# Kernel tuning notes

Hardware: AMD Instinct MI355X
Metric: run time of the kernel (lower is better)

Reference implementation:

```python
"""Hybrid streaming encoder step, YOCO-style dual path.

Layers 0..N_A-1: RMSNorm -> multi-scale retention (RetNet, chunkwise-recurrent, per-token causal) -> residual,
                 RMSNorm -> SwiGLU -> residual.
After layer N_A-1 the residual stream is RMSNorm-ed once and projected to ONE shared K/V (grouped, 4 kv heads)
and per-head log-forget values log f = log_sigmoid(w_f.x + b_f).
Layers N_A..DEPTH-1: RMSNorm -> query proj -> forgetting attention (FoX) over the shared K/V with logit bias
                 F[t]-F[s] (F = cumsum log f), per-token causal, 128-query blocks -> residual; RMSNorm -> SwiGLU -> residual.
Final RMSNorm.

Inputs:
  x_prompt   (BATCH, SEQ, D_MODEL)        first SEQ frames of BATCH new streams (positions 0..SEQ-1)
  x_sample   (DEC_BATCH, DEC_SEQ, D_MODEL) next frames of running streams (positions PAST_LEN..)
  state_ret  (N_A, DEC_BATCH, RET_HEADS, RET_DK, RET_DV)   retention state per A layer
  cache_k    (DEC_BATCH, PAST_LEN, FOX_KV_HEADS, FOX_HD)   shared keys
  cache_v    (DEC_BATCH, PAST_LEN, FOX_KV_HEADS, FOX_HD)   shared values
  cache_logf (DEC_BATCH, PAST_LEN, FOX_HEADS)              shared per-row log-forget values
  then weights.
Output tuple:
  (y_prompt (BATCH,SEQ,D), y_sample (DEC_BATCH,DEC_SEQ,D),
   ret_state_prompt (N_A,BATCH,H,DK,DV), k_prompt (BATCH,SEQ,KVH,HD), v_prompt (BATCH,SEQ,KVH,HD),
   logf_prompt (BATCH,SEQ,FOX_HEADS),
   ret_state_sample (N_A,DEC_BATCH,H,DK,DV), k_sample (DEC_BATCH,DEC_SEQ,KVH,HD), v_sample (DEC_BATCH,DEC_SEQ,KVH,HD),
   logf_sample (DEC_BATCH,DEC_SEQ,FOX_HEADS))
"""
import jax, jax.numpy as jnp
from jax import lax

D_MODEL = 2048
BATCH = 4
SEQ = 8192
DEPTH = 2
DEC_BATCH = 8
DEC_SEQ = 32
PAST_LEN = 1024

CHUNK = 64
N_A = DEPTH // 2
N_B = DEPTH - N_A
RET_HEADS = 8
RET_DK = D_MODEL // RET_HEADS
RET_DV = 2 * D_MODEL // RET_HEADS
RET_QK = RET_HEADS * RET_DK
RET_V = RET_HEADS * RET_DV
ROPE_BASE = 10000.0
FOX_HEADS = 16
FOX_HD = D_MODEL // FOX_HEADS
FOX_KV_HEADS = 4
FOX_GROUP = FOX_HEADS // FOX_KV_HEADS
Q_BLOCK = 128
D_FF = -(-8 * D_MODEL // (3 * 256)) * 256
NORM_EPS = 1e-6
GN_EPS = 1e-5


F32 = jnp.float32


def _rmsnorm(x, g):
    x32 = x.astype(F32)
    y = x32 * lax.rsqrt(jnp.mean(x32 * x32, axis=-1, keepdims=True) + NORM_EPS)
    return (y * g.astype(F32)).astype(x.dtype)


def _swiglu(xn, wg, wu, wd):
    return (jax.nn.silu(xn @ wg) * (xn @ wu)) @ wd


def _rope(x, pos):
    half = x.shape[-1] // 2
    inv = ROPE_BASE ** (-jnp.arange(half, dtype=F32) / half)
    ang = pos.astype(F32)[:, None] * inv[None, :]
    cos = jnp.cos(ang)[None, :, None, :]
    sin = jnp.sin(ang)[None, :, None, :]
    x1, x2 = x[..., :half], x[..., half:]
    return jnp.concatenate([x1 * cos - x2 * sin, x1 * sin + x2 * cos], axis=-1)


def _log_gamma():
    return jnp.log(1.0 - jnp.exp2(-5.0 - jnp.arange(RET_HEADS, dtype=F32)))


def _ret_chunk(S, q, k, v, lg):
    c = q.shape[1]
    idx = jnp.arange(c, dtype=F32)
    diff = idx[:, None] - idx[None, :]
    dmask = jnp.where(diff >= 0, jnp.exp(lg[:, None, None] * jnp.maximum(diff, 0.0)), 0.0)
    scores = jnp.einsum('blhd,bmhd->bhlm', q, k) * dmask[None]
    inner = jnp.einsum('bhlm,bmhe->blhe', scores, v)
    cross = jnp.einsum('blhd,bhde->blhe', q, S) * jnp.exp(lg[None, :] * (idx[:, None] + 1.0))[None, :, :, None]
    kw = jnp.exp(lg[None, :] * (c - 1.0 - idx)[:, None])
    S_new = jnp.exp(lg * c)[None, :, None, None] * S + jnp.einsum('blhd,blhe->bhde', k * kw[None, :, :, None], v)
    return S_new, inner + cross


def _retention(xn, S0, pos, w_in, w_o):
    B, L, _ = xn.shape
    proj = xn @ w_in
    q, k, v, g = jnp.split(proj, [RET_QK, 2 * RET_QK, 2 * RET_QK + RET_V], axis=-1)
    q = _rope(q.reshape(B, L, RET_HEADS, RET_DK).astype(F32), pos)
    k = _rope(k.reshape(B, L, RET_HEADS, RET_DK).astype(F32), pos) * (RET_DK ** -0.5)
    v = v.reshape(B, L, RET_HEADS, RET_DV).astype(F32)
    c = min(CHUNK, L)
    n = L // c
    def to_chunks(t):
        return t.reshape(B, n, c, *t.shape[2:]).swapaxes(0, 1)
    lg = _log_gamma()
    S_fin, o = lax.scan(lambda S, xs: _ret_chunk(S, xs[0], xs[1], xs[2], lg), S0.astype(F32),
                        (to_chunks(q), to_chunks(k), to_chunks(v)))
    o = o.swapaxes(0, 1).reshape(B, L, RET_HEADS, RET_DV)
    mu = jnp.mean(o, axis=-1, keepdims=True)
    var = jnp.mean(jnp.square(o - mu), axis=-1, keepdims=True)
    o = (o - mu) * lax.rsqrt(var + GN_EPS)
    o = o.reshape(B, L, RET_V) * jax.nn.silu(g.astype(F32))
    return o.astype(xn.dtype) @ w_o, S_fin


def _shared_kv(h, norm_kv, w_k, w_v, w_f, b_f):
    B, L, _ = h.shape
    hn = _rmsnorm(h, norm_kv)
    k = (hn @ w_k).reshape(B, L, FOX_KV_HEADS, FOX_HD)
    v = (hn @ w_v).reshape(B, L, FOX_KV_HEADS, FOX_HD)
    logf = jax.nn.log_sigmoid((hn @ w_f).astype(F32) + b_f.astype(F32))
    return k, v, logf


def _fox_block(q, fq, qpos, k, v, fk, kpos):
    s = jnp.einsum('bqkgd,bskd->bkgqs', q, k).astype(F32) * (FOX_HD ** -0.5)
    s = s + jnp.transpose(fq, (0, 2, 3, 1))[..., None] - jnp.transpose(fk, (0, 2, 3, 1))[..., None, :]
    mask = kpos[None, :] <= qpos[:, None]
    p = jax.nn.softmax(jnp.where(mask, s, -jnp.inf), axis=-1)
    return jnp.einsum('bkgqs,bskd->bqkgd', p.astype(v.dtype), v)


def _fox(xn, k, v, F, q_start, w_q, w_o):
    B, Lq, _ = xn.shape
    Lk = k.shape[1]
    q = (xn @ w_q).reshape(B, Lq, FOX_KV_HEADS, FOX_GROUP, FOX_HD)
    Fk = F.reshape(B, Lk, FOX_KV_HEADS, FOX_GROUP)
    Fq = Fk[:, q_start:]
    kpos = jnp.arange(Lk)
    qpos = q_start + jnp.arange(Lq)
    qblk = min(Q_BLOCK, Lq)
    nb = Lq // qblk
    def blocks(t):
        return t.reshape(B, nb, qblk, *t.shape[2:]).swapaxes(0, 1)
    o = lax.map(lambda a: _fox_block(a[0], a[1], a[2], k, v, Fk, kpos),
                (blocks(q), blocks(Fq), qpos.reshape(nb, qblk)))
    o = o.swapaxes(0, 1).reshape(B, Lq, FOX_HEADS * FOX_HD)
    return o @ w_o


def setup_inputs(seed: int = 0) -> dict:
    key = jax.random.key(seed)
    ks = jax.random.split(key, 24)
    def w(k, shape, fan_in):
        return jax.random.normal(k, shape, F32) * (fan_in ** -0.5)
    def gain(k, shape):
        return 1.0 + 0.02 * jax.random.normal(k, shape, F32)
    return {
        'x_prompt': jax.random.normal(ks[0], (BATCH, SEQ, D_MODEL), F32),
        'x_sample': jax.random.normal(ks[1], (DEC_BATCH, DEC_SEQ, D_MODEL), F32),
        'state_ret': 0.5 * jax.random.normal(ks[2], (N_A, DEC_BATCH, RET_HEADS, RET_DK, RET_DV), F32),
        'cache_k': jax.random.normal(ks[3], (DEC_BATCH, PAST_LEN, FOX_KV_HEADS, FOX_HD), F32),
        'cache_v': jax.random.normal(ks[4], (DEC_BATCH, PAST_LEN, FOX_KV_HEADS, FOX_HD), F32),
        'cache_logf': jax.nn.log_sigmoid(4.0 + jax.random.normal(ks[5], (DEC_BATCH, PAST_LEN, FOX_HEADS), F32)),
        'norm_mix': gain(ks[6], (DEPTH, D_MODEL)),
        'norm_ffn': gain(ks[7], (DEPTH, D_MODEL)),
        'norm_kv': gain(ks[8], (D_MODEL,)),
        'norm_final': gain(ks[9], (D_MODEL,)),
        'w_ret_in': w(ks[10], (N_A, D_MODEL, 2 * RET_QK + 2 * RET_V), D_MODEL),
        'w_ret_o': w(ks[11], (N_A, RET_V, D_MODEL), RET_V),
        'w_kv_k': w(ks[12], (D_MODEL, FOX_KV_HEADS * FOX_HD), D_MODEL),
        'w_kv_v': w(ks[13], (D_MODEL, FOX_KV_HEADS * FOX_HD), D_MODEL),
        'w_kv_f': w(ks[14], (D_MODEL, FOX_HEADS), D_MODEL),
        'b_kv_f': jnp.linspace(1.0, 6.0, FOX_HEADS, dtype=F32) + 0.1 * jax.random.normal(ks[15], (FOX_HEADS,), F32),
        'w_fox_q': w(ks[16], (N_B, D_MODEL, FOX_HEADS * FOX_HD), D_MODEL),
        'w_fox_o': w(ks[17], (N_B, FOX_HEADS * FOX_HD, D_MODEL), FOX_HEADS * FOX_HD),
        'w_ffn_gate': w(ks[18], (DEPTH, D_MODEL, D_FF), D_MODEL),
        'w_ffn_up': w(ks[19], (DEPTH, D_MODEL, D_FF), D_MODEL),
        'w_ffn_down': w(ks[20], (DEPTH, D_FF, D_MODEL), D_FF),
    }


def reference(x_prompt, x_sample, state_ret, cache_k, cache_v, cache_logf, norm_mix, norm_ffn, norm_kv,
              norm_final, w_ret_in, w_ret_o, w_kv_k, w_kv_v, w_kv_f, b_kv_f, w_fox_q, w_fox_o,
              w_ffn_gate, w_ffn_up, w_ffn_down):
    Bp, Lp, _ = x_prompt.shape
    Ls = x_sample.shape[1]
    past = cache_k.shape[1]
    pos_p = jnp.arange(Lp)
    pos_s = past + jnp.arange(Ls)
    hp, hs = x_prompt, x_sample
    S_p_list, S_s_list = [], []
    for layer in range(DEPTH):
        if layer < N_A:
            S0p = jnp.zeros((Bp, RET_HEADS, RET_DK, RET_DV), F32)
            yp, Sp = _retention(_rmsnorm(hp, norm_mix[layer]), S0p, pos_p, w_ret_in[layer], w_ret_o[layer])
            ys, Ss = _retention(_rmsnorm(hs, norm_mix[layer]), state_ret[layer], pos_s, w_ret_in[layer], w_ret_o[layer])
            S_p_list.append(Sp)
            S_s_list.append(Ss)
        else:
            if layer == N_A:
                k_p, v_p, lf_p = _shared_kv(hp, norm_kv, w_kv_k, w_kv_v, w_kv_f, b_kv_f)
                k_s, v_s, lf_s = _shared_kv(hs, norm_kv, w_kv_k, w_kv_v, w_kv_f, b_kv_f)
                F_p = jnp.cumsum(lf_p, axis=1)
                k_all = jnp.concatenate([cache_k.astype(k_s.dtype), k_s], axis=1)
                v_all = jnp.concatenate([cache_v.astype(v_s.dtype), v_s], axis=1)
                F_s = jnp.cumsum(jnp.concatenate([cache_logf.astype(F32), lf_s], axis=1), axis=1)
            j = layer - N_A
            yp = _fox(_rmsnorm(hp, norm_mix[layer]), k_p, v_p, F_p, 0, w_fox_q[j], w_fox_o[j])
            ys = _fox(_rmsnorm(hs, norm_mix[layer]), k_all, v_all, F_s, past, w_fox_q[j], w_fox_o[j])
        hp = hp + yp
        hs = hs + ys
        hp = hp + _swiglu(_rmsnorm(hp, norm_ffn[layer]), w_ffn_gate[layer], w_ffn_up[layer], w_ffn_down[layer])
        hs = hs + _swiglu(_rmsnorm(hs, norm_ffn[layer]), w_ffn_gate[layer], w_ffn_up[layer], w_ffn_down[layer])
    y_prompt = _rmsnorm(hp, norm_final)
    y_sample = _rmsnorm(hs, norm_final)
    ret_state_prompt = jnp.stack(S_p_list, axis=0)
    ret_state_sample = jnp.stack(S_s_list, axis=0)
    return (y_prompt, y_sample, ret_state_prompt, k_p, v_p, lf_p, ret_state_sample, k_s, v_s, lf_s)
```

## Files before the change

kernel.hip:

```cpp
#include <hip/hip_runtime.h>
#include <hip/hip_cooperative_groups.h>
#include <cstdio>
#include <cstdint>
namespace cg = cooperative_groups;
__device__ __forceinline__ int opaque_tid() { int t = threadIdx.x; asm volatile("" : "+v"(t)); return t; }
namespace pg8 {
#define PG8_LAS __attribute__((address_space(3)))
typedef unsigned short bf16_t;
typedef short bf16x8 __attribute__((ext_vector_type(8)));
typedef float f32x4 __attribute__((ext_vector_type(4)));
typedef unsigned u32x4 __attribute__((ext_vector_type(4)));
constexpr int BM = 256, BK = 64, HALF = 128, HTB = HALF * BK * 2  , STAGE_BYTES = 8 * HTB, NXCD = 8, WGM = 8;

__host__ __device__ __forceinline__ int lds_byte(int r, int c) { const int st = (r >> 4) * 2 + (c >> 5), rr = r & 15, cc = c & 31, ob = rr * 64 + cc * 2; return st * 1024 + (ob ^ (((ob >> 9) & 1) << 5)); }
__host__ __device__ __forceinline__ void stage_rc(int b, int& R, int& C) { const int st = b / 1024, sb = b % 1024, swz = sb ^ (((sb >> 9) & 1) << 5); R = (st >> 1) * 16 + swz / 64; C = (st & 1) * 32 + (swz % 64) / 2; }
__host__ __device__ __forceinline__ int perm32(int rho) { const int n = rho >> 4, i = rho & 15; return 8 * (i >> 2) + 4 * n + (i & 3); }

struct Unit { int pm, pn; };
struct Gemm { const bf16_t* A; const bf16_t* Bt; int M, N, K, lda; };

struct StaticOrder {
    int nM, nN, nwg, G, c;
    __host__ __device__ void init(int M, int N, int G_, int c_) { nM = M / BM; nN = N / BM; nwg = nM * nN; G = G_; c = c_; }
    __host__ __device__ bool next(int i, Unit& u) const {
// ... 485 lines not shown
    if constexpr (F32) {
#pragma unroll
        for (int e = 8; e < 16; ++e) S.tq[e] = *(const f32x4*)QROW(e); SBAR(); }
#undef QROW
    pv_tile<0, SK>(o, vb0, pa0, pa1, pa2, pa3, ACT(even ? NT - 2 : NT - 1));
    if (even) { MASKT(pB0, pB1, NT - 1); partialSM(pB0, pB1, m_reg, mnB, alB); __syncthreads(); RESC(alB);
        finishSM(pB0, pB1, alB, l_reg, pa0, pa1, pa2, pa3); SBAR(); pv_tile<1, SK>(o, vb0, pa0, pa1, pa2, pa3, ACT(NT - 1)); }
    SBAR(); SEAM_K0();
    if (hi == 0) li_l[r32] = l_reg; asm volatile("s_waitcnt lgkmcnt(0)" ::: "memory");
    float rli[16];
#pragma unroll
    for (int r = 0; r < 16; ++r) rli[r] = __builtin_amdgcn_rcpf(li_l[crow(r, hi)]);
    TOut* Ow = cur.O + (size_t)(wid * QBLK) * OS;
#pragma unroll
    for (int r = 0; r < 16; ++r) { const int orow = crow(r, hi);
#pragma unroll
        for (int d0 = 0; d0 < 4; ++d0) { const float v = o[d0][r] * rli[r];
            if constexpr (same_t<TOut, float>::v) { Ow[(size_t)orow * OS + d0 * 32 + r32] = v; }
            else { const float vn = __shfl_xor(v, 1);
                   if ((r32 & 1) == 0) *(unsigned*)(Ow + (size_t)orow * OS + d0 * 32 + r32) = cvtpk(v, vn); } } }
    if constexpr (F32) {
#pragma unroll
        for (int d0 = 0; d0 < 8; ++d0) S.qr[d0] = pack8(S.tq[2 * d0], S.tq[2 * d0 + 1]); }
    __syncthreads();
#undef RESC
#undef KBASE
#undef ACT
#undef MASKT
#undef SEAM_K0
#undef HALF_STEP
}
#undef ROW
#undef VMW
#undef VMWN
#undef SLOAD_H
#undef SWRITE_HK
#undef SWRITE_HV
#undef SWRITE_H
#undef SLOAD_F
#undef SWRITE_KF
#undef SWRITE_VF

__host__ __device__ inline int swa_nramp(int nqb, int W, int qoff) { const int t = W - 1 - qoff; const int n = t < 0 ? 0 : t / QB + 1; return n > nqb ? nqb : n; }
__host__ __device__ inline int swa_nx(int nqb, int nramp, int order) { return (order & ORDER_PAIRED) ? (nramp + 1) / 2 + (nqb - nramp) : nqb; }
struct SwaItem { int bh, qb0, qb1; };
__device__ __forceinline__ SwaItem swa_decode(int L, int nb, int nh, int nhkv, int nqb, int nx, int nramp, int order) {
    const int G = nh / nhkv; SwaItem it; int x;
    if ((order & ORDER_XCD) && (nb * nhkv) % 8 == 0) { const int xcd = L & 7, k = L >> 3, per = G * nx, gi = k / per, r = k - gi * per;
        it.bh = (gi * 8 + xcd) * G + r / nx; x = r % nx; }
    else { it.bh = L / nx; x = L - it.bh * nx; }
    if (order & ORDER_PAIRED) { const int ns = nqb - nramp;
        if (x < ns) { it.qb0 = it.qb1 = nqb - 1 - x; } else { it.qb0 = x - ns; it.qb1 = nramp - 1 - it.qb0; } }
    else { it.qb0 = it.qb1 = ((order & 3) == ORDER_REVERSED) ? nqb - 1 - x : x; }
    return it;
}
typedef unsigned short bf16;
__device__ __forceinline__ BlockRef<bf16, bf16> mk_ref(const SwaItem& it, int pass, const bf16* Q, const bf16* K, const bf16* V, bf16* O, const float* FB) {
    const int qb = pass ? it.qb1 : it.qb0, b = it.bh >> 4, h = it.bh & 15, kvh = h >> 2;
    BlockRef<bf16, bf16> r;
    r.Q = Q + ((size_t)b * 8192 + (size_t)qb * QB) * QS + h * 128; r.O = O + ((size_t)b * 8192 + (size_t)qb * QB) * OS + h * 128;
    r.K = K + (size_t)b * 8192 * KS + kvh * 128; r.V = V + (size_t)b * 8192 * KS + kvh * 128; r.FB = FB + (size_t)it.bh * 8192; r.P0 = qb * QB;
    return r;
}
__device__ __forceinline__ void attn_phase(char* lds, const bf16* Q, const bf16* K, const bf16* V, bf16* O, const float* FB) {
    constexpr int nb = 4, nh = 16, nhkv = 4, nqb = 32, W = 8192, order = ORDER_PAIRED | ORDER_XCD;
    const int nramp = swa_nramp(nqb, W, 0), nx = swa_nx(nqb, nramp, order), total = nx * nb * nh, stride = gridDim.x;
    int L = blockIdx.x; if (L >= total) return;
    SwaItem it = swa_decode(L, nb, nh, nhkv, nqb, nx, nramp, order); int pass = 0;
    BlockRef<bf16, bf16> cur = mk_ref(it, 0, Q, K, V, O, FB);
    Seam<bf16> S;
    causal_swa_prime<bf16, bf16>(cur, W, lds, S);
    for (;;) {
        const bool more_pass = pass == 0 && it.qb1 != it.qb0, more_item = L + stride < total, last = !more_pass && !more_item;
        SwaItem itn = it; int passn = pass + 1, Ln = L;
        if (!more_pass) { passn = 0; Ln = more_item ? L + stride : L; itn = swa_decode(Ln, nb, nh, nhkv, nqb, nx, nramp, order); }
        const BlockRef<bf16, bf16> nxt = last ? cur : mk_ref(itn, passn, Q, K, V, O, FB);
        causal_swa_block<bf16, bf16>(cur, nxt, 8192, W, lds, S);
        if (last) break;
        cur = nxt; it = itn; pass = passn; L = Ln;
    }
}
}
constexpr size_t WS_WIN = 0, WS_WRO = 50331648, WS_WGU0 = 67108864, WS_WGU1 = 113246208, WS_WDN0 = 159383552, WS_WDN1 = 182452224,
                 WS_WO = 205520896, WS_WKVF = 213909504  , WS_COS = 227540992, WS_SIN = 231735296, WS_FB = 235929600, WS_FS = WS_FB + 2097152, WS_SSQ = WS_FS + 540672  ,
                 WS_BIG = 239075328;
constexpr size_t SZ_ROWS2K = (size_t)TALL * DM * 2;
constexpr size_t BIG_XN = 0, BIG_ACT = SZ_ROWS2K, BIG_HKV = BIG_ACT + (size_t)TALL * DFF * 2, BIG_KB = BIG_HKV + SZ_ROWS2K, BIG_VB = BIG_KB + (size_t)TP * 512 * 2,
                 BIG_KALL = BIG_VB + (size_t)TP * 512 * 2, BIG_VALL = BIG_KALL + (size_t)8 * LKS * 512 * 2, BIG_END = BIG_VALL + (size_t)8 * LKS * 512 * 2;
static_assert(BIG_END <= (size_t)TALL * NPROJ * 2, "layer-1 buffers fit in the PROJ region");
constexpr size_t WS_END = WS_BIG + (size_t)TALL * NPROJ * 2;
static_assert(WS_END <= (size_t)1073741824, "workspace fits 1 GiB");
constexpr size_t OUT_Y = 0, OUT_SP = 67633152, OUT_KP = 71827456, OUT_VP = 88604672, OUT_LFP = 105381888, OUT_SS = 105906176, OUT_KS = 114294784, OUT_VS = 114425856, OUT_LFS = 114556928;
constexpr int NWAVES = 8, LDS_BYTES = 149504;

struct Params { const float* in[21]; float* out; unsigned char* ws; };

__device__ __forceinline__ float wave_sum(float v) {
#pragma unroll
    for (int o = 1; o < 64; o <<= 1) v += __shfl_xor(v, o);
    return v;
}
__device__ __forceinline__ float bf2f(unsigned short b) { return __uint_as_float(((unsigned)b) << 16); }
__device__ __forceinline__ unsigned pk2(float lo, float hi) { return pg8::cvt_pk_bf16(lo, hi); }

__device__ __forceinline__ void transpose_item(const float* W, int K, int N, bf16_t* WT, int k0, int n0, int drow0, LAS float* scr, int lane, const float* gain = nullptr) {
#pragma unroll 8
    for (int i = 0; i < 32; ++i) { const int kk = 2 * i + (lane >> 5); scr[kk * 33 + (lane & 31)] = W[(size_t)(k0 + kk) * N + n0 + (lane & 31)] * (gain ? gain[k0 + kk] : 1.f); }
    asm volatile("s_waitcnt lgkmcnt(0)" ::: "memory");
    const int c = lane & 7;
#pragma unroll
    for (int j = 0; j < 4; ++j) { const int n = (lane >> 3) + 8 * j; const LAS float* s = scr + (8 * c) * 33 + n;
        u32x4 o; o.x = pk2(s[0 * 33], s[1 * 33]); o.y = pk2(s[2 * 33], s[3 * 33]); o.z = pk2(s[4 * 33], s[5 * 33]); o.w = pk2(s[6 * 33], s[7 * 33]);
        *(u32x4*)(WT + (size_t)(drow0 + n) * K + k0 + 8 * c) = o; }
    asm volatile("s_waitcnt lgkmcnt(0)" ::: "memory");
}
__device__ __forceinline__ void tr_plain(const float* W, int K, int N, bf16_t* WT, int row_off, LAS float* scr, int item, int lane, const float* gain = nullptr) {
    const int nblk = N / 32, kb = item / nblk, nb = item % nblk; transpose_item(W, K, N, WT, 64 * kb, 32 * nb, row_off + 32 * nb, scr, lane, gain);
}
__device__ __forceinline__ void tr_gu(const float* W, bf16_t* WT, int up, LAS float* scr, int item, int lane, const float* gain) {
    const int nblk = DFF / 32, kb = item / nblk, nb = item % nblk, n0 = 32 * nb; transpose_item(W, DM, DFF, WT, 64 * kb, n0, (n0 >> 7) * 256 + up * 128 + (n0 & 127), scr, lane, gain);
}
template <int MODE  >
__device__ __forceinline__ void rms_row(const float* xrow, const float* g1, bf16_t* o1, const float* g2, bf16_t* o2, float* of, int lane) {
    const f32x4* xr = (const f32x4*)xrow + lane;
    f32x4 v[8]; float s = 0.f;
#pragma unroll
    for (int j = 0; j < 8; ++j) { v[j] = xr[64 * j]; s += (v[j].x * v[j].x + v[j].y * v[j].y) + (v[j].z * v[j].z + v[j].w * v[j].w); }
    const float rs = 1.0f / sqrtf(wave_sum(s) * (1.f / DM) + 1e-6f);
#pragma unroll
    for (int j = 0; j < 8; ++j) { const f32x4 ga = ((const f32x4*)g1)[64 * j + lane]; const f32x4 y = v[j] * rs;
        if (MODE == 2) { ((f32x4*)of)[64 * j + lane] = y * ga; }
        else { u32x2 w; w.x = pk2(y.x * ga.x, y.y * ga.y); w.y = pk2(y.z * ga.z, y.w * ga.w); ((u32x2*)o1)[64 * j + lane] = w;
            if (MODE == 1) { const f32x4 gb = ((const f32x4*)g2)[64 * j + lane]; u32x2 w2; w2.x = pk2(y.x * gb.x, y.y * gb.y); w2.y = pk2(y.z * gb.z, y.w * gb.w); ((u32x2*)o2)[64 * j + lane] = w2; } } }
}

namespace ret {
constexpr int QOFF = 0, KOFF = 33792, STOFF = 67584, VOFF = 101376, POFF = 110592, RS = 528, VS = 144;
typedef short v4i16_t __attribute__((ext_vector_type(4)));
__device__ __forceinline__ bf16x8 frag_rm(const LAS char* base, int stride, int i0, int k0, int fr, int fq) { return *(const LAS bf16x8*)(base + (i0 + fr) * stride + (k0 + 8 * fq) * 2); }
__device__ __forceinline__ s16x4 tr4(const LAS char* p) { return __builtin_bit_cast(s16x4, __builtin_amdgcn_ds_read_tr16_b64_v4i16((LAS v4i16_t*)p)); }
__device__ __forceinline__ bf16x8 frag_tr(const LAS char* base, int stride, int k0, int i0, int fr, int fq) {
    const LAS char* p = base + (k0 + 8 * fq + (fr >> 2)) * stride + (i0 + 4 * (fr & 3)) * 2;
    const s16x4 a = tr4(p), b = tr4(p + 4 * stride);
    return (bf16x8){a[0], a[1], a[2], a[3], b[0], b[1], b[2], b[3]};
}
#define MFMA16(X, Y, C) __builtin_amdgcn_mfma_f32_16x16x32_bf16(X, Y, C, 0, 0, 0)
__device__ __forceinline__ void ret_item(LAS char* lds, const bf16_t* pin, bf16_t* pout  , int nchunks, int c, int h, int es, const float* S0, float* Sout) {
    const int tid = opaque_tid(), wid = __builtin_amdgcn_readfirstlane(tid >> 6), lane = tid & 63, fr = lane & 15, fq = lane >> 4, lt = wid >> 1, half = wid & 1;
    const float lg2 = __log2f(1.0f - exp2f(-5.0f - (float)h)), gam = exp2f(lg2), gc1 = exp2f(lg2 * (float)(c - 1));
    f32x4 accT[8];
    const int eT = 16 * lt + fr;
#pragma unroll
    for (int i = 0; i < 8; ++i) { const int d0 = 16 * (8 * half + i) + 4 * fq;
#pragma unroll
        for (int r = 0; r < 4; ++r) accT[i][r] = S0 ? S0[(size_t)(d0 + r) * 512 + es * 64 + eT] : 0.f;
        u32x2 w; w.x = pk2(accT[i][0], accT[i][1]); w.y = pk2(accT[i][2], accT[i][3]); *(LAS u32x2*)(lds + STOFF + eT * RS + d0 * 2) = w; }
    u32x4 rq[4], rk[4], rv;
    const bf16_t* gq = pin + h * 256; const bf16_t* gk = pin + 2048 + h * 256; const bf16_t* gv = pin + 4096 + h * 512 + es * 64;
#define RET_LOAD(n) do { _Pragma("unroll") for (int i = 0; i < 4; ++i) { const int p = tid + 512 * i, row = p >> 5, ch = p & 31; const size_t go = (size_t)((n) * 64 + row) * NPROJ + ch * 8; \
            if (row < c) { rq[i] = *(const u32x4*)(gq + go); rk[i] = *(const u32x4*)(gk + go); } else { rq[i] = (u32x4){0u, 0u, 0u, 0u}; rk[i] = (u32x4){0u, 0u, 0u, 0u}; } } \
        { const int row = tid >> 3, ch = tid & 7; if (row < c) rv = *(const u32x4*)(gv + (size_t)((n) * 64 + row) * NPROJ + ch * 8); else rv = (u32x4){0u, 0u, 0u, 0u}; } } while (0)
    RET_LOAD(0);
    for (int n = 0; n < nchunks; ++n) {
#pragma unroll
        for (int i = 0; i < 4; ++i) { const int p = tid + 512 * i, row = p >> 5, ch = p & 31; *(LAS u32x4*)(lds + QOFF + row * RS + ch * 16) = rq[i]; *(LAS u32x4*)(lds + KOFF + row * RS + ch * 16) = rk[i]; }
        *(LAS u32x4*)(lds + VOFF + (tid >> 3) * VS + (tid & 7) * 16) = rv;
        if (n + 1 < nchunks) RET_LOAD(n + 1);
// ... 5 lines not shown
        for (int ks = 0; ks < 8; ++ks) { const int k0 = 32 * ks;
            const bf16x8 yq = frag_rm(lds + QOFF, RS, 16 * lt, k0, fr, fq);
#pragma unroll
            for (int j = 0; j < 2; ++j) { const bf16x8 xk = frag_rm(lds + KOFF, RS, 16 * (2 * half + j), k0, fr, fq); accS[j] = MFMA16(xk, yq, accS[j]); }
#pragma unroll
            for (int j = 0; j < 2; ++j) { const bf16x8 xs = frag_rm(lds + STOFF, RS, 16 * (2 * half + j), k0, fr, fq); accC[j] = MFMA16(xs, yq, accC[j]); } }
        const int lrow = 16 * lt + fr;
#pragma unroll
        for (int j = 0; j < 2; ++j) { const int m0 = 16 * (2 * half + j) + 4 * fq; f32x4 s = accS[j];
#pragma unroll
            for (int r = 0; r < 4; ++r) s[r] = (m0 + r <= lrow) ? s[r] : 0.f;
            u32x2 w; w.x = pk2(s[0], s[1]); w.y = pk2(s[2], s[3]); *(LAS u32x2*)(lds + POFF + lrow * VS + m0 * 2) = w; }
        __syncthreads();
        f32x4 accO[2];
#pragma unroll
        for (int j = 0; j < 2; ++j) accO[j] = accC[j] * gam;
#pragma unroll
        for (int ks = 0; ks < 2; ++ks) { const int k0 = 32 * ks;
            const bf16x8 yp = frag_rm(lds + POFF, VS, 16 * lt, k0, fr, fq);
#pragma unroll
            for (int j = 0; j < 2; ++j) { const bf16x8 xv = frag_tr(lds + VOFF, VS, k0, 16 * (2 * half + j), fr, fq); accO[j] = MFMA16(xv, yp, accO[j]); } }
        if (lrow < c) {
#pragma unroll
            for (int j = 0; j < 2; ++j) { u32x2 w; w.x = pk2(accO[j][0], accO[j][1]); w.y = pk2(accO[j][2], accO[j][3]);
                *(u32x2*)(pout + (size_t)(n * 64 + lrow) * 4096 + h * 512 + es * 64 + 16 * (2 * half + j) + 4 * fq) = w; } }
#pragma unroll
        for (int i = 0; i < 8; ++i) accT[i] = accT[i] * gam;
#pragma unroll
        for (int ks = 0; ks < 2; ++ks) { const int k0 = 32 * ks;
            const bf16x8 yv = frag_tr(lds + VOFF, VS, k0, 16 * lt, fr, fq);
#pragma unroll
            for (int i = 0; i < 8; ++i) { const bf16x8 xk = frag_tr(lds + KOFF, RS, k0, 16 * (8 * half + i), fr, fq); accT[i] = MFMA16(xk, yv, accT[i]); } }
#pragma unroll
        for (int i = 0; i < 8; ++i) { accT[i] = accT[i] * gc1; const int d0 = 16 * (8 * half + i) + 4 * fq;
            u32x2 w; w.x = pk2(accT[i][0], accT[i][1]); w.y = pk2(accT[i][2], accT[i][3]); *(LAS u32x2*)(lds + STOFF + eT * RS + d0 * 2) = w; }
        __syncthreads();
    }
#undef RET_LOAD
#pragma unroll
    for (int i = 0; i < 8; ++i) { const int d0 = 16 * (8 * half + i) + 4 * fq;
#pragma unroll
        for (int r = 0; r < 4; ++r) Sout[(size_t)(d0 + r) * 512 + es * 64 + eT] = accT[i][r]; }
}
}
__device__ __forceinline__ void sample_attn(LAS char* lds, const bf16_t* QBp, const bf16_t* KALL, const bf16_t* VALL, const float* FS, bf16_t* AO) {
    const int tid = opaque_tid(), wid = __builtin_amdgcn_readfirstlane(tid >> 6), lane = tid & 63;
    LAS float* qf = (LAS float*)(lds + wid * 5120); LAS float* pf = qf + 128;
    const int gw = blockIdx.x * NWAVES + wid, NGW = gridDim.x * NWAVES;
    for (int item = gw; item < 8 * 16 * 32; item += NGW) {
        const int b = item >> 9, h = (item >> 5) & 15, qi = item & 31, kvh = h >> 2, qpos = PASTL + qi, row = TP + b * 32 + qi;
        const bf16_t* q = QBp + (size_t)row * DM + h * 128;
        qf[lane] = bf2f(q[lane]); qf[lane + 64] = bf2f(q[lane + 64]);
        asm volatile("s_waitcnt lgkmcnt(0)" ::: "memory");
        const float* F = FS + (size_t)(b * 16 + h) * LKS; const float Fq = F[qpos];
        const bf16_t* Kb = KALL + (size_t)b * LKS * 512 + kvh * 128; const bf16_t* Vb = VALL + (size_t)b * LKS * 512 + kvh * 128;
        float sc[17]; float mx = -1e30f;
#pragma unroll
        for (int t = 0; t < 17; ++t) { const int j = lane + 64 * t; float s = -__builtin_inff();
            if (j <= qpos) { const u32x4* kr = (const u32x4*)(Kb + (size_t)j * 512); float a = 0.f;
#pragma unroll 4
                for (int c8 = 0; c8 < 16; ++c8) { const u32x4 kv = kr[c8]; const LAS f32x4* qq = (const LAS f32x4*)(qf + 8 * c8); const f32x4 q0 = qq[0], q1 = qq[1];
                    a += __uint_as_float(kv.x << 16) * q0.x + __uint_as_float(kv.x & 0xffff0000u) * q0.y + __uint_as_float(kv.y << 16) * q0.z + __uint_as_float(kv.y & 0xffff0000u) * q0.w
                       + __uint_as_float(kv.z << 16) * q1.x + __uint_as_float(kv.z & 0xffff0000u) * q1.y + __uint_as_float(kv.w << 16) * q1.z + __uint_as_float(kv.w & 0xffff0000u) * q1.w; }
                s = a * 0.08838834764831845f + (Fq - F[j]); }
            sc[t] = s; mx = fmaxf(mx, s); }
#pragma unroll
        for (int o = 1; o < 64; o <<= 1) mx = fmaxf(mx, __shfl_xor(mx, o));
        float sum = 0.f;
#pragma unroll
        for (int t = 0; t < 17; ++t) { const float p = __expf(sc[t] - mx); sum += p; pf[lane + 64 * t] = p; }
        sum = wave_sum(sum);
        asm volatile("s_waitcnt lgkmcnt(0)" ::: "memory");
        float o0 = 0.f, o1 = 0.f;
        for (int j = 0; j < PASTL + 32; j += 8) {
            unsigned vv[8]; float p[8];
#pragma unroll
            for (int u = 0; u < 8; ++u) { vv[u] = *(const unsigned*)(Vb + (size_t)(j + u) * 512 + 2 * lane); p[u] = pf[j + u]; }
#pragma unroll
            for (int u = 0; u < 8; ++u) { o0 += p[u] * __uint_as_float(vv[u] << 16); o1 += p[u] * __uint_as_float(vv[u] & 0xffff0000u); } }
        const float inv = 1.0f / sum;
        *(unsigned*)(AO + (size_t)row * DM + h * 128 + 2 * lane) = pk2(o0 * inv, o1 * inv);
        asm volatile("s_waitcnt lgkmcnt(0)" ::: "memory");
    }
}

#define KARG(i) ((unsigned char*)(((const volatile __attribute__((address_space(4))) unsigned long long*)__builtin_amdgcn_kernarg_segment_ptr())[i]))
#define INF(i) ((const float*)KARG(i))
#define OUTP ((float*)KARG(21))
#define WSP (KARG(22))
#define BIGP (KARG(22) + WS_BIG)
#define PH_IDS const int tid = opaque_tid(), lane = tid & 63, wave = __builtin_amdgcn_readfirstlane(tid >> 6); const int G = gridDim.x, gw = blockIdx.x * NWAVES + wave, NGW = G * NWAVES; const size_t gt = (size_t)blockIdx.x * 512 + tid, NGT = (size_t)G * 512; (void)lane; (void)gw; (void)NGW; (void)gt; (void)NGT

__device__ __forceinline__ void ph_prologue(LAS unsigned char* lds) {
    PH_IDS; unsigned char* ws = WSP;
    bf16_t* WIN = (bf16_t*)(ws + WS_WIN); bf16_t* WRO = (bf16_t*)(ws + WS_WRO); bf16_t* WKVF = (bf16_t*)(ws + WS_WKVF);
    LAS float* scr = (LAS float*)(lds + wave * 16384);
    constexpr int I0 = 32 * 384, I1 = 64 * 64;
    for (int it = gw; it < I0 + I1; it += NGW) { int r = it;
        if (r < I0) { tr_plain(INF(10), DM, NPROJ, WIN, 0, scr, r, lane); continue; } r -= I0;
        tr_plain(INF(11), 4096, DM, WRO, 0, scr, r, lane);
    }
    { const float* wf = INF(14); const float* nkv = INF(8);
      for (size_t i = gt; i < (size_t)256 * DM; i += NGT) { const int r = (int)(i >> 11), k = (int)(i & 2047); WKVF[(size_t)(1024 + r) * DM + k] = r < 16 ? (bf16_t)(pk2(wf[k * 16 + r] * nkv[k], 0.f) & 0xffffu) : (bf16_t)0; }
      float* ssq = (float*)(ws + WS_SSQ); for (size_t i = gt; i < (size_t)3 * TALL; i += NGT) ssq[i] = 0.f; }
    { float* COS = (float*)(ws + WS_COS); float* SIN = (float*)(ws + WS_SIN);
      for (size_t i = gt; i < (size_t)SEQ * 128; i += NGT) { const int pos = (int)(i >> 7), d = (int)(i & 127);
        const float inv = exp2f(-(float)d * (13.287712379549449f / 128.f));
        const double rev = (double)pos * (double)inv * 0.15915494309189535; const float fr = (float)(rev - __builtin_floor(rev));
        COS[i] = __builtin_amdgcn_cosf(fr); SIN[i] = __builtin_amdgcn_sinf(fr); } }
    { const float* x_p = INF(0); const float* x_s = INF(1); const float* nm = INF(6); bf16_t* XN0 = (bf16_t*)OUTP;
      for (int m = gw; m < TALL; m += NGW) rms_row<0>(m < TP ? x_p + (size_t)m * DM : x_s + (size_t)(m - TP) * DM, nm, XN0 + (size_t)m * DM, nullptr, nullptr, nullptr, lane); }
}
template <int JOB> __device__ __forceinline__ void ph_conv(LAS unsigned char* lds) {
    const int tid = opaque_tid(), lane = tid & 63, wave = __builtin_amdgcn_readfirstlane(tid >> 6);
    const int G = gridDim.x, first = G > 16 ? 8 : 0;
    if ((int)blockIdx.x < first) return;
    const int gw = ((int)blockIdx.x - first) * NWAVES + wave, NGW = (G - first) * NWAVES;
    unsigned char* ws = WSP; LAS float* scr = (LAS float*)(lds + wave * 16384);
    constexpr int IG = 32 * 176, ID = 88 * 64, IQ = 32 * 64, IK = 32 * 16;
    if (JOB == 1) {
        bf16_t* WGU0 = (bf16_t*)(ws + WS_WGU0); bf16_t* WDN0 = (bf16_t*)(ws + WS_WDN0);
        for (int it = gw; it < 2 * IG + ID; it += NGW) { int r = it;
            if (r < IG) { tr_gu(INF(18), WGU0, 0, scr, r, lane, INF(7)); continue; } r -= IG;
            if (r < IG) { tr_gu(INF(19), WGU0, 1, scr, r, lane, INF(7)); continue; } r -= IG;
            tr_plain(INF(20), DFF, DM, WDN0, 0, scr, r, lane); }
    } else {
        bf16_t* WGU1 = (bf16_t*)(ws + WS_WGU1); bf16_t* WDN1 = (bf16_t*)(ws + WS_WDN1); bf16_t* WO = (bf16_t*)(ws + WS_WO); bf16_t* WKVF = (bf16_t*)(ws + WS_WKVF);
        for (int it = gw; it < 2 * IQ + 2 * IK + 2 * IG + ID; it += NGW) { int r = it;
            if (r < IQ) { tr_plain(INF(16), DM, DM, WKVF, 1280, scr, r, lane, INF(6) + DM); continue; } r -= IQ;
            if (r < IK) { tr_plain(INF(12), DM, 512, WKVF, 0, scr, r, lane, INF(8)); continue; } r -= IK;
            if (r < IK) { tr_plain(INF(13), DM, 512, WKVF, 512, scr, r, lane, INF(8)); continue; } r -= IK;
            if (r < IQ) { tr_plain(INF(17), DM, DM, WO, 0, scr, r, lane); continue; } r -= IQ;
            if (r < IG) { tr_gu(INF(18) + (size_t)DM * DFF, WGU1, 0, scr, r, lane, INF(7) + DM); continue; } r -= IG;
            if (r < IG) { tr_gu(INF(19) + (size_t)DM * DFF, WGU1, 1, scr, r, lane, INF(7) + DM); continue; } r -= IG;
            tr_plain(INF(20) + (size_t)DFF * DM, DFF, DM, WDN1, 0, scr, r, lane); }
    }
}
__device__ __forceinline__ void ph_retin(LAS unsigned char* lds) {
    unsigned char* ws = WSP;
    pg8::Gemm g{(const bf16_t*)OUTP, (const bf16_t*)(ws + WS_WIN), TALL, NPROJ, DM, DM}; pg8::StaticOrder S; S.init(TALL, NPROJ, (int)gridDim.x, (int)blockIdx.x);
    pg8::EpiRetIn E{(bf16_t*)(ws + WS_BIG), (const float*)(ws + WS_COS), (const float*)(ws + WS_SIN)};
    pg8::gemm_phase<pg8::EpiRetIn, pg8::StaticOrder, true, true>(lds, g, S, E);
}
__device__ __forceinline__ void ph_retention(LAS unsigned char* lds) {
    const int G = gridDim.x;
    for (int it = blockIdx.x; it < 256; it += G) { const int bh = (it & 7) * 4 + (it >> 6), es = (it >> 3) & 7, b = bh >> 3, h = bh & 7;
        ret::ret_item((LAS char*)lds, (const bf16_t*)BIGP + (size_t)b * SEQ * NPROJ, (bf16_t*)OUTP + (size_t)b * SEQ * 4096, 128, 64, h, es, nullptr, OUTP + OUT_SP + (size_t)(b * 8 + h) * 256 * 512); }
    for (int it = blockIdx.x; it < 512; it += G) { const int bh = (it & 7) * 8 + (it >> 6), es = (it >> 3) & 7, b = bh >> 3, h = bh & 7;
        ret::ret_item((LAS char*)lds, (const bf16_t*)BIGP + (size_t)(TP + b * 32) * NPROJ, (bf16_t*)OUTP + (size_t)(TP + b * 32) * 4096, 1, 32, h, es, INF(2) + (size_t)(b * 8 + h) * 256 * 512, OUTP + OUT_SS + (size_t)(b * 8 + h) * 256 * 512); }
}
__device__ __forceinline__ void ph_groupnorm() {
    PH_IDS; bf16_t* PROJ = (bf16_t*)BIGP; const bf16_t* OB = (const bf16_t*)OUTP;
    for (int it = gw; it < TALL * 8; it += NGW) { const int row = it >> 3, h = it & 7;
        bf16_t* op = PROJ + (size_t)row * NPROJ + 4096 + h * 512 + lane * 8; const u32x4 ov = *(const u32x4*)(OB + (size_t)row * 4096 + h * 512 + lane * 8), gv = *(const u32x4*)(op + 4096);
        float o[8], g[8]; const unsigned ow[4] = {ov.x, ov.y, ov.z, ov.w}, gwd[4] = {gv.x, gv.y, gv.z, gv.w};
#pragma unroll
        for (int j = 0; j < 4; ++j) { o[2 * j] = __uint_as_float(ow[j] << 16); o[2 * j + 1] = __uint_as_float(ow[j] & 0xffff0000u); g[2 * j] = __uint_as_float(gwd[j] << 16); g[2 * j + 1] = __uint_as_float(gwd[j] & 0xffff0000u); }
        float s = 0.f;
#pragma unroll
        for (int j = 0; j < 8; ++j) s += o[j];
        const float mu = wave_sum(s) * (1.f / 512.f); float q = 0.f;
#pragma unroll
        for (int j = 0; j < 8; ++j) { o[j] -= mu; q += o[j] * o[j]; }
        const float rstd = 1.0f / sqrtf(wave_sum(q) * (1.f / 512.f) + 1e-5f);
#pragma unroll
        for (int j = 0; j < 8; ++j) o[j] = o[j] * rstd * pg8::silu_f(g[j]);
// ... 12 lines not shown
    float* ssq = ssq_idx >= 0 ? (float*)(ws + WS_SSQ) + (size_t)ssq_idx * TALL + TP : nullptr;
    for (int it = blockIdx.x; it < 256; it += gridDim.x) {
        const int n0 = (it >> 1) * 16, row = (it & 1) * 128 + 16 * wave + fr;
        const bf16_t* bp = Wt + (size_t)(n0 + fr) * K + 8 * fq; const bf16_t* ap = A + (size_t)row * lda + 8 * fq;
        f32x4 acc = {0.f, 0.f, 0.f, 0.f};
        bf16x8 bA[8], aA[8], bB[8], aB[8];
#define SR_LOAD(B_, A_, kk) do { _Pragma("unroll") for (int s_ = 0; s_ < 8; ++s_) { B_[s_] = *(const bf16x8*)(bp + (kk) + 32 * s_); A_[s_] = *(const bf16x8*)(ap + (kk) + 32 * s_); } } while (0)
#define SR_MMA(B_, A_) do { _Pragma("unroll") for (int s_ = 0; s_ < 8; ++s_) acc = __builtin_amdgcn_mfma_f32_16x16x32_bf16(B_[s_], A_[s_], acc, 0, 0, 0); } while (0)
        SR_LOAD(bA, aA, 0);
        for (int k0 = 0; k0 < K; k0 += 512) {
            SR_LOAD(bB, aB, k0 + 256);
            SR_MMA(bA, aA);
            if (k0 + 512 < K) SR_LOAD(bA, aA, k0 + 512);
            SR_MMA(bB, aB);
        }
#undef SR_LOAD
#undef SR_MMA
        float* o = Hs + (size_t)row * DM + n0 + 4 * fq;
        const f32x4 v = *(const f32x4*)o + acc; *(f32x4*)o = v;
        if (hb) { u32x2 w; w.x = pk2(v[0], v[1]); w.y = pk2(v[2], v[3]); *(u32x2*)(hb + (size_t)(TP + row) * DM + n0 + 4 * fq) = w; }
        if (ssq) { float ss = (v[0] * v[0] + v[1] * v[1]) + (v[2] * v[2] + v[3] * v[3]); ss += __shfl_xor(ss, 16); ss += __shfl_xor(ss, 32);
            if (fq == 0) (void)__hip_atomic_fetch_add(ssq + row, ss, __ATOMIC_RELAXED, __HIP_MEMORY_SCOPE_AGENT); }
    }
}
template <int MODE> __device__ __forceinline__ void ph_rms(const float* g1, size_t o1_off, const float* g2, size_t o2_off) {
    PH_IDS; float* Hres = OUTP + OUT_Y; unsigned char* ws = WSP;
    for (int m = gw; m < TALL; m += NGW) rms_row<MODE>(Hres + (size_t)m * DM, g1, (bf16_t*)(ws + o1_off) + (size_t)m * DM, g2, (bf16_t*)(ws + o2_off) + (size_t)m * DM, Hres + (size_t)m * DM, lane);
}
__device__ __forceinline__ void ph_cache_cvt() {
    PH_IDS; const float* cache_k = INF(3); const float* cache_v = INF(4); bf16_t* KALL = (bf16_t*)(BIGP + BIG_KALL); bf16_t* VALL = (bf16_t*)(BIGP + BIG_VALL);
    for (size_t i = gt; i < (size_t)8 * PASTL * 512 / 4; i += NGT) { const size_t e = i * 4, b = e / ((size_t)PASTL * 512), r = e % ((size_t)PASTL * 512);
        const f32x4 kv = *(const f32x4*)(cache_k + e), vv = *(const f32x4*)(cache_v + e); u32x2 w; w.x = pk2(kv.x, kv.y); w.y = pk2(kv.z, kv.w); *(u32x2*)(KALL + b * LKS * 512 + r) = w;
        w.x = pk2(vv.x, vv.y); w.y = pk2(vv.z, vv.w); *(u32x2*)(VALL + b * LKS * 512 + r) = w; }
}
__device__ __forceinline__ void ph_kvfq(LAS unsigned char* lds) {
    unsigned char* ws = WSP; unsigned char* big = ws + WS_BIG; float* out = OUTP;
    pg8::Gemm g{(const bf16_t*)(big + BIG_XN), (const bf16_t*)(ws + WS_WKVF), TALL, 3328, DM, DM}; pg8::StaticOrder S; S.init(TALL, 3328, (int)gridDim.x, (int)blockIdx.x);
    pg8::EpiKVFQ E{out + OUT_KP, out + OUT_VP, out + OUT_LFP, out + OUT_KS, out + OUT_VS, out + OUT_LFS, (bf16_t*)(big + BIG_KB), (bf16_t*)(big + BIG_VB), (bf16_t*)(big + BIG_KALL), (bf16_t*)(big + BIG_VALL),
                    (bf16_t*)(big + BIG_ACT), INF(15), (const float*)(ws + WS_SSQ) + (size_t)1 * TALL};
    pg8::gemm_phase<pg8::EpiKVFQ, pg8::StaticOrder, true, true>(lds, g, S, E);
}
__device__ __forceinline__ void ph_cumsum(LAS unsigned char* lds) {
    PH_IDS; const float* cache_lf = INF(5); const float* out = OUTP; float* FB = (float*)(WSP + WS_FB); float* FS = (float*)(WSP + WS_FS);
    for (int it = blockIdx.x; it < 64 + 128; it += G) {
        LAS float* wtot = (LAS float*)lds;
        const bool smp = it >= 64; const int bh = smp ? it - 64 : it, b = bh >> 4, h = bh & 15, Ls = smp ? LKS : SEQ, per = smp ? 3 : 16, j0 = tid * per;
        float v[16]; float s = 0.f;
#pragma unroll
        for (int i = 0; i < 16; ++i) { const int j = j0 + i; float x = 0.f;
            if (i < per && j < Ls) x = smp ? (j < PASTL ? cache_lf[((size_t)b * PASTL + j) * 16 + h] : out[OUT_LFS + ((size_t)b * 32 + (j - PASTL)) * 16 + h]) : out[OUT_LFP + ((size_t)b * SEQ + j) * 16 + h];
            s += x; v[i] = s; }
        float inc = s;
#pragma unroll
        for (int o = 1; o < 64; o <<= 1) { const float t = __shfl_up(inc, o); if (lane >= o) inc += t; }
        if (lane == 63) wtot[wave] = inc;
        __syncthreads();
        float base = inc - s;
        for (int w = 0; w < wave; ++w) base += wtot[w];
#pragma unroll
        for (int i = 0; i < 16; ++i) { const int j = j0 + i; if (i < per && j < Ls) { const float F = base + v[i];
            if (smp) FS[(size_t)bh * LKS + j] = F; else FB[(size_t)bh * SEQ + j] = -F * 11.313708498984761f; } }
        __syncthreads();
    }
}
__device__ __forceinline__ void ph_attn(unsigned char* lds_raw) {
    unsigned char* ws = WSP; unsigned char* big = ws + WS_BIG;
    fox::attn_phase((char*)lds_raw, (const bf16_t*)(big + BIG_ACT), (const bf16_t*)(big + BIG_KB), (const bf16_t*)(big + BIG_VB), (bf16_t*)(big + BIG_XN), (const float*)(ws + WS_FB));
}
__device__ __forceinline__ void ph_sattn(LAS unsigned char* lds) {
    unsigned char* ws = WSP; unsigned char* big = ws + WS_BIG;
    sample_attn((LAS char*)lds, (const bf16_t*)(big + BIG_ACT), (const bf16_t*)(big + BIG_KALL), (const bf16_t*)(big + BIG_VALL), (const float*)(ws + WS_FS), (bf16_t*)(big + BIG_XN));
}
__device__ __forceinline__ void ph_gateup(LAS unsigned char* lds, const unsigned char* a_ptr, size_t w_off, int ssq_idx) {
    unsigned char* ws = WSP; unsigned char* big = ws + WS_BIG;
    pg8::Gemm g{(const bf16_t*)a_ptr, (const bf16_t*)(ws + w_off), TALL, 2 * DFF, DM, DM}; pg8::StaticOrder S; S.init(TALL, 2 * DFF, (int)gridDim.x, (int)blockIdx.x);
    pg8::EpiSwiglu E{(bf16_t*)(big + BIG_ACT), (const float*)(ws + WS_SSQ) + (size_t)ssq_idx * TALL};
    pg8::gemm_phase<pg8::EpiSwiglu, pg8::StaticOrder, true, true>(lds, g, S, E);
}

__global__ void __launch_bounds__(NWAVES * 64, 2) yoco_fwd(Params P) {
    extern __shared__ __attribute__((aligned(16))) unsigned char lds_raw[];
    cg::grid_group grid = cg::this_grid();
    LAS unsigned char* lds = (LAS unsigned char*)lds_raw;
    ph_prologue(lds);                                                                                   grid.sync();
    ph_retin(lds);                                                                                      grid.sync();
    ph_retention(lds);                                                                                  grid.sync();
    ph_groupnorm();                                                                                     grid.sync();
    ph_res_gemm<true>(lds, BIGP + 4096 * 2, WS_WRO, 4096, NPROJ, (bf16_t*)(OUTP + OUT_KP), 0); ph_conv<1>(lds);   grid.sync();
    ph_gateup(lds, (const unsigned char*)(OUTP + OUT_KP), WS_WGU0, 0);                                  grid.sync();
    ph_res_gemm<false>(lds, BIGP + BIG_ACT, WS_WDN0, DFF, DFF, (bf16_t*)(BIGP + BIG_XN), 1); ph_cache_cvt(); ph_conv<2>(lds);   grid.sync();
    ph_kvfq(lds);                                                                                       grid.sync();
    ph_cumsum(lds);                                                                                     grid.sync();
    ph_attn(lds_raw); __syncthreads(); ph_sattn(lds);                                                   grid.sync();
    ph_res_gemm<false, TP>(lds, BIGP + BIG_XN, WS_WO, DM, DM, (bf16_t*)(BIGP + BIG_HKV), 2); ph_sample_res(BIGP + BIG_XN + (size_t)TP * DM * 2, DM, WS_WO, DM, (bf16_t*)(BIGP + BIG_HKV), 2);   grid.sync();
    ph_gateup(lds, BIGP + BIG_HKV, WS_WGU1, 2);                                                         grid.sync();
    ph_res_gemm<false, TP>(lds, BIGP + BIG_ACT, WS_WDN1, DFF, DFF, nullptr, -1); ph_sample_res(BIGP + BIG_ACT + (size_t)TP * DFF * 2, DFF, WS_WDN1, DFF, nullptr, -1);   grid.sync();
    ph_rms<2>(INF(9), 0, nullptr, 0);
}

extern "C" void kernel_launch(void* const* d_in, const int* in_sizes, int n_in, void* d_out, int out_size, void* d_ws, size_t ws_size, hipStream_t stream) {
    static int grid = 0;
    if (grid == 0) {
        if (n_in != 21 || ws_size < WS_END) { fprintf(stderr, "kernel_launch: unexpected n_in %d / ws_size %zu (need %zu)\n", n_in, ws_size, (size_t)WS_END); grid = -1; return; }
        int dev = 0, cus = 0, per_cu = 0;
        (void)hipGetDevice(&dev); (void)hipDeviceGetAttribute(&cus, hipDeviceAttributeMultiprocessorCount, dev);
        if (hipFuncSetAttribute((const void*)yoco_fwd, hipFuncAttributeMaxDynamicSharedMemorySize, LDS_BYTES) != hipSuccess) { fprintf(stderr, "kernel_launch: hipFuncSetAttribute failed\n"); grid = -1; return; }
        if (hipOccupancyMaxActiveBlocksPerMultiprocessor(&per_cu, (const void*)yoco_fwd, NWAVES * 64, LDS_BYTES) != hipSuccess || per_cu < 1) { fprintf(stderr, "kernel_launch: occupancy query says %d\n", per_cu); per_cu = 1; }
        (void)hipGetLastError();
        grid = cus > 0 ? cus : 256;
    }
    if (grid < 0) return;
    Params p{};
    for (int i = 0; i < 21; ++i) p.in[i] = (const float*)d_in[i];
    p.out = (float*)d_out; p.ws = (unsigned char*)d_ws;
    void* args[] = {&p};
    hipError_t e = hipLaunchCooperativeKernel((const void*)yoco_fwd, dim3(grid), dim3(NWAVES * 64), args, LDS_BYTES, stream);
    if (e != hipSuccess) fprintf(stderr, "cooperative launch failed: %s (grid %d)\n", hipGetErrorString(e), grid);
}
```

Measured before the change: 10.27 ms.

## Replace cooperative grid syncs with hierarchical per-XCD atomic barrier

Swaps most cooperative-groups grid.sync calls for a custom two-level barrier. Blocks first arrive on a counter for their XCD, and the last arriver in each XCD then meets the others on a top-level counter. Per-XCD block counts are discovered at runtime, and the barrier words are zeroed with a memset before each launch. The aim is to cut grid-wide synchronisation latency across about a dozen phase boundaries. The cost is extra memset work and relaxed-atomic correctness risk, including a spin timeout that breaks out silently.

```diff
diff --git a/kernel.hip b/kernel.hip
--- a/kernel.hip
+++ b/kernel.hip
@@ -591,7 +591,7 @@
 }
 }
 constexpr size_t WS_WIN = 0, WS_WRO = 50331648, WS_WGU0 = 67108864, WS_WGU1 = 113246208, WS_WDN0 = 159383552, WS_WDN1 = 182452224,
-                 WS_WO = 205520896, WS_WKVF = 213909504  , WS_COS = 227540992, WS_SIN = 231735296, WS_FB = 235929600, WS_FS = WS_FB + 2097152, WS_SSQ = WS_FS + 540672  ,
+                 WS_WO = 205520896, WS_WKVF = 213909504  , WS_COS = 227540992, WS_SIN = 231735296, WS_FB = 235929600, WS_FS = WS_FB + 2097152, WS_SSQ = WS_FS + 540672  , WS_BAR = WS_SSQ + 396288  ,
                  WS_BIG = 239075328;
 constexpr size_t SZ_ROWS2K = (size_t)TALL * DM * 2;
 constexpr size_t BIG_XN = 0, BIG_ACT = SZ_ROWS2K, BIG_HKV = BIG_ACT + (size_t)TALL * DFF * 2, BIG_KB = BIG_HKV + SZ_ROWS2K, BIG_VB = BIG_KB + (size_t)TP * 512 * 2,
@@ -763,6 +763,74 @@
         *(unsigned*)(AO + (size_t)row * DM + h * 128 + 2 * lane) = pk2(o0 * inv, o1 * inv);
         asm volatile("s_waitcnt lgkmcnt(0)" ::: "memory");
     }
+}
+
+#define XB_TMO      128
+#define XB_XCNT(j)  (256  + 64 * (j))
+#define XB_XSUB(j)  (1280 + 64 * (j))
+#define XB_XGEN(j)  (2304 + 64 * (j))
+#define XB_TOP      3328
+#define XB_TOPGEN   3392
+#define XCD_BAR_WORDS 3456
+#define XB_SPIN_CAP (1u << 18)
+
+__device__ __forceinline__ unsigned xb_ld(unsigned* p)              { return __hip_atomic_load(p, __ATOMIC_RELAXED, __HIP_MEMORY_SCOPE_AGENT); }
+__device__ __forceinline__ unsigned xb_add(unsigned* p, unsigned v) { return __hip_atomic_fetch_add(p, v, __ATOMIC_RELAXED, __HIP_MEMORY_SCOPE_AGENT); }
+__device__ __forceinline__ unsigned xb_xcc_id() { return (unsigned)__builtin_amdgcn_s_getreg((3 << 11) | 20) & 0xFu; }
+#define XB_SPIN(cond, bar) do { unsigned _sp = 0; while (cond) { __builtin_amdgcn_s_sleep(1); \
+    if ((++_sp & 255u) == 0u) { if (xb_ld(&(bar)[XB_TMO])) break; if (_sp > XB_SPIN_CAP) { atomicAdd(&(bar)[XB_TMO], 1u); break; } } } } while (0)
+
+struct XcdBarrier {
+    unsigned* bar; unsigned x;
+    volatile LAS unsigned* st;
+};
+
+__device__ __forceinline__ XcdBarrier xcd_barrier_post(unsigned* bar, volatile LAS unsigned* st) {
+    XcdBarrier b; b.bar = bar; b.x = xb_xcc_id(); b.st = st;
+    if (threadIdx.x == 0) (void)xb_add(&bar[XB_XCNT(b.x)], 1u);
+    return b;
+}
+__device__ __forceinline__ void xcd_barrier_complete(unsigned* bar, unsigned x, unsigned& nloc, unsigned& nx) {
+    const unsigned G = gridDim.x * gridDim.y * gridDim.z;
+    unsigned sum, cnt, mine, sp = 0u;
+    for (;;) {
+        sum = 0u; cnt = 0u; mine = 0u;
+#pragma unroll
+        for (unsigned j = 0; j < 16; ++j) { const unsigned c = xb_ld(&bar[XB_XCNT(j)]); sum += c; cnt += (c > 0u) ? 1u : 0u; mine = (j == x) ? c : mine; }
+        if (sum == G) break;
+        __builtin_amdgcn_s_sleep(1);
+        if ((++sp & 255u) == 0u) { if (xb_ld(&bar[XB_TMO])) break; if (sp > XB_SPIN_CAP) { atomicAdd(&bar[XB_TMO], 1u); break; } }
+    }
+    nloc = mine > 0u ? mine : 1u; nx = cnt > 0u ? cnt : 1u;
+}
+
+__device__ __forceinline__ void xcd_barrier(const XcdBarrier& b) {
+    asm volatile("s_waitcnt vmcnt(0)" ::: "memory");
+    __syncthreads();
+    if (threadIdx.x == 0) {
+        unsigned* bar = b.bar;
+        __builtin_amdgcn_s_waitcnt(0);
+        unsigned nloc = b.st[0], nx = b.st[1];
+        if (nloc == 0u) { xcd_barrier_complete(bar, b.x, nloc, nx); b.st[0] = nloc; b.st[1] = nx; }
+        const unsigned old = xb_add(&bar[XB_XSUB(b.x)], 1u);
+        const unsigned gen = old / nloc;
+        if (old + 1u == (gen + 1u) * nloc) {
+            __builtin_amdgcn_fence(__ATOMIC_RELEASE, "agent");
+            asm volatile("s_waitcnt vmcnt(0)" ::: "memory");
+            const unsigned og = xb_add(&bar[XB_TOP], 1u);
+            const unsigned tg = og / nx;
+            if (og + 1u == (tg + 1u) * nx) xb_add(&bar[XB_TOPGEN], 1u);
+            else XB_SPIN(xb_ld(&bar[XB_TOPGEN]) == tg, bar);
+            __builtin_amdgcn_fence(__ATOMIC_ACQUIRE, "agent");
+            xb_add(&bar[XB_XGEN(b.x)], 1u);
+            asm volatile("s_waitcnt vmcnt(0)" ::: "memory");
+        } else {
+            XB_SPIN(xb_ld(&bar[XB_XGEN(b.x)]) == gen, bar);
+            __builtin_amdgcn_fence(__ATOMIC_ACQUIRE, "agent");
+            asm volatile("s_waitcnt vmcnt(0)" ::: "memory");
+        }
+    }
+    __syncthreads();
 }
 
 #define KARG(i) ((unsigned char*)(((const volatile __attribute__((address_space(4))) unsigned long long*)__builtin_amdgcn_kernarg_segment_ptr())[i]))
@@ -941,19 +1009,24 @@
     extern __shared__ __attribute__((aligned(16))) unsigned char lds_raw[];
     cg::grid_group grid = cg::this_grid();
     LAS unsigned char* lds = (LAS unsigned char*)lds_raw;
+    volatile LAS unsigned* bst = (volatile LAS unsigned*)(lds + 148480);
+    if (opaque_tid() < 2) bst[opaque_tid()] = 0u;
+    __syncthreads();
+    const XcdBarrier xbar = xcd_barrier_post((unsigned*)(WSP + WS_BAR), bst);
+#define GSYNC() xcd_barrier(xbar)
     ph_prologue(lds);                                                                                   grid.sync();
-    ph_retin(lds);                                                                                      grid.sync();
-    ph_retention(lds);                                                                                  grid.sync();
-    ph_groupnorm();                                                                                     grid.sync();
-    ph_res_gemm<true>(lds, BIGP + 4096 * 2, WS_WRO, 4096, NPROJ, (bf16_t*)(OUTP + OUT_KP), 0); ph_conv<1>(lds);   grid.sync();
-    ph_gateup(lds, (const unsigned char*)(OUTP + OUT_KP), WS_WGU0, 0);                                  grid.sync();
-    ph_res_gemm<false>(lds, BIGP + BIG_ACT, WS_WDN0, DFF, DFF, (bf16_t*)(BIGP + BIG_XN), 1); ph_cache_cvt(); ph_conv<2>(lds);   grid.sync();
-    ph_kvfq(lds);                                                                                       grid.sync();
-    ph_cumsum(lds);                                                                                     grid.sync();
-    ph_attn(lds_raw); __syncthreads(); ph_sattn(lds);                                                   grid.sync();
-    ph_res_gemm<false, TP>(lds, BIGP + BIG_XN, WS_WO, DM, DM, (bf16_t*)(BIGP + BIG_HKV), 2); ph_sample_res(BIGP + BIG_XN + (size_t)TP * DM * 2, DM, WS_WO, DM, (bf16_t*)(BIGP + BIG_HKV), 2);   grid.sync();
-    ph_gateup(lds, BIGP + BIG_HKV, WS_WGU1, 2);                                                         grid.sync();
-    ph_res_gemm<false, TP>(lds, BIGP + BIG_ACT, WS_WDN1, DFF, DFF, nullptr, -1); ph_sample_res(BIGP + BIG_ACT + (size_t)TP * DFF * 2, DFF, WS_WDN1, DFF, nullptr, -1);   grid.sync();
+    ph_retin(lds);                                                                                      GSYNC();
+    ph_retention(lds);                                                                                  GSYNC();
+    ph_groupnorm();                                                                                     GSYNC();
+    ph_res_gemm<true>(lds, BIGP + 4096 * 2, WS_WRO, 4096, NPROJ, (bf16_t*)(OUTP + OUT_KP), 0); ph_conv<1>(lds);   GSYNC();
+    ph_gateup(lds, (const unsigned char*)(OUTP + OUT_KP), WS_WGU0, 0);                                  GSYNC();
+    ph_res_gemm<false>(lds, BIGP + BIG_ACT, WS_WDN0, DFF, DFF, (bf16_t*)(BIGP + BIG_XN), 1); ph_cache_cvt(); ph_conv<2>(lds);   GSYNC();
+    ph_kvfq(lds);                                                                                       GSYNC();
+    ph_cumsum(lds);                                                                                     GSYNC();
+    ph_attn(lds_raw); __syncthreads(); ph_sattn(lds);                                                   GSYNC();
+    ph_res_gemm<false, TP>(lds, BIGP + BIG_XN, WS_WO, DM, DM, (bf16_t*)(BIGP + BIG_HKV), 2); ph_sample_res(BIGP + BIG_XN + (size_t)TP * DM * 2, DM, WS_WO, DM, (bf16_t*)(BIGP + BIG_HKV), 2);   GSYNC();
+    ph_gateup(lds, BIGP + BIG_HKV, WS_WGU1, 2);                                                         GSYNC();
+    ph_res_gemm<false, TP>(lds, BIGP + BIG_ACT, WS_WDN1, DFF, DFF, nullptr, -1); ph_sample_res(BIGP + BIG_ACT + (size_t)TP * DFF * 2, DFF, WS_WDN1, DFF, nullptr, -1);   GSYNC();
     ph_rms<2>(INF(9), 0, nullptr, 0);
 }
 
@@ -969,6 +1042,7 @@
         grid = cus > 0 ? cus : 256;
     }
     if (grid < 0) return;
+    if (hipMemsetAsync((char*)d_ws + WS_BAR, 0, XCD_BAR_WORDS * 4, stream) != hipSuccess) { fprintf(stderr, "kernel_launch: memset of the barrier words failed\n"); return; }
     Params p{};
     for (int i = 0; i < 21; ++i) p.in[i] = (const float*)d_in[i];
     p.out = (float*)d_out; p.ws = (unsigned char*)d_ws;
```

Measured after the change: 10.19 ms. About the same (-0.8%).
